# Performance work log

Hardware: AMD Instinct MI355X
Metric: run time of the kernel (lower is better)

The kernel has to match this reference:

```python
import jax
import jax.numpy as jnp
from jax import lax


D_MODEL = 1024
BATCH = 32
SEQ = 2048
DEPTH = 4

GRID_W = 64
CTX_LEN = 256
CONV_W = 256
GMLP_W = 256
GMLP_GROUPS = 4
CHUNK = 128
N_Q_HEADS = 8
N_KV_HEADS = 2
HEAD_DIM = 64
Q_PER_KV = N_Q_HEADS // N_KV_HEADS
ATTN_W = N_Q_HEADS * HEAD_DIM
KV_W = N_KV_HEADS * HEAD_DIM
WINDOW = 128
BLOCK = 128
ROPE_BASE = 10000.0
N_BRANCH = 3
D_FF = 2816
N_MOD = 9
EPS = 1e-6
NEG_INF = -1e30

OFF_CB = 0
OFF_CC = OFF_CB + CONV_W
OFF_CH = OFF_CC + CONV_W
OFF_GU = OFF_CH + CONV_W
OFF_GV = OFF_GU + GMLP_W
OFF_Q = OFF_GV + GMLP_W
OFF_K = OFF_Q + ATTN_W
OFF_V = OFF_K + KV_W
OFF_GATE = OFF_V + KV_W
PROJ_W = OFF_GATE + N_BRANCH * D_MODEL


def rmsnorm(x, g):
    xf = x.astype(jnp.float32)
    y = xf * lax.rsqrt(jnp.mean(xf * xf, axis=-1, keepdims=True) + EPS)
    return (y * g.astype(jnp.float32)).astype(x.dtype)


def layernorm(x, g, b):
    xf = x.astype(jnp.float32)
    mu = jnp.mean(xf, axis=-1, keepdims=True)
    var = jnp.mean(jnp.square(xf - mu), axis=-1, keepdims=True)
    y = (xf - mu) * lax.rsqrt(var + EPS)
    return (y * g.astype(jnp.float32) + b.astype(jnp.float32)).astype(x.dtype)


def ada_in(t, g, shift, scale):
    return rmsnorm(t, g) * (1 + scale) + shift


def swiglu(z, w_in, w_out):
    a, u = jnp.split(z @ w_in, 2, axis=-1)
    return (jax.nn.silu(a) * u) @ w_out


def short_conv(z, w):
    zp = jnp.pad(z, ((0, 0), (1, 1), (0, 0)))
    return zp[:, :-2] * w[0] + zp[:, 1:-1] * w[1] + zp[:, 2:] * w[2]


def chunk_mlp(u, v, ln_g, ln_b, ws, bs):
    b, n, _ = u.shape
    u = jax.nn.gelu(u)
    v = layernorm(jax.nn.gelu(v), ln_g, ln_b)
    vc = v.reshape(b, n // CHUNK, CHUNK, GMLP_GROUPS, GMLP_W // GMLP_GROUPS)
    s = jnp.einsum('gpq,bcqgd->bcpgd', ws, vc) + bs.T[None, None, :, :, None]
    return u * s.reshape(b, n, GMLP_W)


def axial_rope(n, dtype):
    rows = n // GRID_W
    r, col = jnp.meshgrid(jnp.arange(rows), jnp.arange(GRID_W), indexing='ij')
    r = r.reshape(-1).astype(jnp.float32)
    col = col.reshape(-1).astype(jnp.float32)
    half = HEAD_DIM // 2
    inv = ROPE_BASE ** (-jnp.arange(0, half, 2, dtype=jnp.float32) / half)
    ang_r = r[:, None] * inv[None, :]
    ang_c = col[:, None] * inv[None, :]
    ang = jnp.concatenate([ang_r, ang_r, ang_c, ang_c], axis=-1)
    return jnp.cos(ang).astype(dtype), jnp.sin(ang).astype(dtype)


def apply_rope(x, cos, sin):
    xs = x.reshape(x.shape[:-1] + (2, 2, HEAD_DIM // 4))
    rot = jnp.stack([-xs[..., 1, :], xs[..., 0, :]], axis=-2).reshape(x.shape)
    return x * cos[None, :, None, :] + rot * sin[None, :, None, :]


def head_q(proj, q_g):
    q = proj[..., OFF_Q:OFF_K].reshape(proj.shape[:2] + (N_Q_HEADS, HEAD_DIM))
    return rmsnorm(q, q_g)


def head_kv(pkv, k_g):
    shp = pkv.shape[:2] + (N_KV_HEADS, HEAD_DIM)
    k = rmsnorm(pkv[..., :KV_W].reshape(shp), k_g)
    v = pkv[..., KV_W:].reshape(shp)
    return k, v


def windowed_attention(q, k, v, kc, vc, sink):
    b, n = q.shape[:2]
    nb = n // BLOCK
    scale = HEAD_DIM ** -0.5
    qb = q.reshape(b, nb, BLOCK, N_KV_HEADS, Q_PER_KV, HEAD_DIM).transpose(1, 0, 2, 3, 4, 5)
    pad = ((0, 0), (BLOCK, BLOCK), (0, 0), (0, 0))
    kp = jnp.pad(k, pad).reshape(b, nb + 2, BLOCK, N_KV_HEADS, HEAD_DIM)
    vp = jnp.pad(v, pad).reshape(b, nb + 2, BLOCK, N_KV_HEADS, HEAD_DIM)

    def band(t):
        return jnp.concatenate([t[:, :-2], t[:, 1:-1], t[:, 2:]], axis=2).transpose(1, 0, 2, 3, 4)

    ks, vs = band(kp), band(vp)
    blk = jnp.arange(nb)[:, None, None]
    qpos = blk * BLOCK + jnp.arange(BLOCK)[None, :, None]
    kpos = blk * BLOCK - BLOCK + jnp.arange(3 * BLOCK)[None, None, :]
    mask = (jnp.abs(kpos - qpos) <= WINDOW) & (kpos >= 0) & (kpos < n)
    sink_l = sink.astype(jnp.float32).reshape(1, N_KV_HEADS, Q_PER_KV, 1, 1)
    n_band = 3 * BLOCK

    def one_block(args):
        qblk, kblk, vblk, m = args
        s_lat = jnp.einsum('bqhgd,bkhd->bhgqk', qblk, kblk).astype(jnp.float32) * scale
        s_lat = jnp.where(m[None, None, None], s_lat, NEG_INF)
        s_ctx = jnp.einsum('bqhgd,bkhd->bhgqk', qblk, kc).astype(jnp.float32) * scale
        s_snk = jnp.broadcast_to(sink_l, s_lat.shape[:-1] + (1,))
        p = jax.nn.softmax(jnp.concatenate([s_lat, s_ctx, s_snk], axis=-1), axis=-1)
        p_lat = p[..., :n_band].astype(vblk.dtype)
        p_ctx = p[..., n_band:-1].astype(vblk.dtype)
        return (jnp.einsum('bhgqk,bkhd->bqhgd', p_lat, vblk)
                + jnp.einsum('bhgqk,bkhd->bqhgd', p_ctx, vc))

    o = lax.map(one_block, (qb, ks, vs, mask))
    return o.transpose(1, 0, 2, 3, 4, 5).reshape(b, n, ATTN_W)


def context_attention(q, k, v, sink):
    b, n = q.shape[:2]
    scale = HEAD_DIM ** -0.5
    qg = q.reshape(b, n, N_KV_HEADS, Q_PER_KV, HEAD_DIM)
    s = jnp.einsum('bqhgd,bkhd->bhgqk', qg, k).astype(jnp.float32) * scale
    s_snk = jnp.broadcast_to(sink.astype(jnp.float32).reshape(1, N_KV_HEADS, Q_PER_KV, 1, 1), s.shape[:-1] + (1,))
    p = jax.nn.softmax(jnp.concatenate([s, s_snk], axis=-1), axis=-1)[..., :-1].astype(v.dtype)
    return jnp.einsum('bhgqk,bkhd->bqhgd', p, v).reshape(b, n, ATTN_W)


def mixer_merge(proj, y_attn, conv_w, ln_g, ln_b, ws, bs, b_gate, w_bc, w_bg, w_ba, w_o):
    y_conv = proj[..., OFF_CB:OFF_CC] * short_conv(proj[..., OFF_CC:OFF_CH] * proj[..., OFF_CH:OFF_GU], conv_w)
    y_gmlp = chunk_mlp(proj[..., OFF_GU:OFF_GV], proj[..., OFF_GV:OFF_Q], ln_g, ln_b, ws, bs)
    gates = jax.nn.sigmoid(proj[..., OFF_GATE:].reshape(proj.shape[:2] + (N_BRANCH, D_MODEL)) + b_gate)
    merged = (gates[..., 0, :] * (y_conv @ w_bc)
              + gates[..., 1, :] * (y_gmlp @ w_bg)
              + gates[..., 2, :] * (y_attn @ w_ba))
    return merged @ w_o


def setup_inputs(seed: int = 0) -> dict:
    key = jax.random.key(seed)
    ks = jax.random.split(key, 24)

    def nrm(k, shape, scale):
        return jax.random.normal(k, shape, jnp.float32) * scale

    L = DEPTH
    return {
        'x': nrm(ks[0], (BATCH, SEQ, D_MODEL), 1.0),
        'c': nrm(ks[1], (BATCH, D_MODEL), 1.0),
        'ctx': nrm(ks[2], (BATCH, CTX_LEN, D_MODEL), 1.0),
        'c_ctx': nrm(ks[3], (D_MODEL,), 1.0),
        'w_mod': nrm(ks[4], (L, D_MODEL, N_MOD * D_MODEL), 0.5 * D_MODEL ** -0.5),
        'b_mod': nrm(ks[5], (L, N_MOD * D_MODEL), 0.02),
        'norm_g': 1.0 + nrm(ks[6], (L, 3, D_MODEL), 0.02),
        'ffn_w_in': nrm(ks[7], (L, 2, D_MODEL, 2 * D_FF), D_MODEL ** -0.5),
        'ffn_w_out': nrm(ks[8], (L, 2, D_FF, D_MODEL), D_FF ** -0.5),
        'w_in': nrm(ks[9], (L, D_MODEL, PROJ_W), D_MODEL ** -0.5),
        'b_gate': nrm(ks[10], (L, N_BRANCH, D_MODEL), 0.02),
        'conv_w': nrm(ks[11], (L, 3, CONV_W), 3 ** -0.5),
        'gmlp_ln_g': 1.0 + nrm(ks[12], (L, GMLP_W), 0.02),
        'gmlp_ln_b': nrm(ks[13], (L, GMLP_W), 0.02),
        'gmlp_ws': nrm(ks[14], (L, GMLP_GROUPS, CHUNK, CHUNK), CHUNK ** -0.5),
        'gmlp_bs': 1.0 + nrm(ks[15], (L, GMLP_GROUPS, CHUNK), 0.02),
        'q_norm_g': 1.0 + nrm(ks[16], (L, HEAD_DIM), 0.02),
        'k_norm_g': 1.0 + nrm(ks[17], (L, HEAD_DIM), 0.02),
        'attn_sink': nrm(ks[18], (L, N_Q_HEADS), 0.5),
        'w_branch_conv': nrm(ks[19], (L, CONV_W, D_MODEL), CONV_W ** -0.5),
        'w_branch_gmlp': nrm(ks[20], (L, GMLP_W, D_MODEL), GMLP_W ** -0.5),
        'w_branch_attn': nrm(ks[21], (L, ATTN_W, D_MODEL), ATTN_W ** -0.5),
        'w_out': nrm(ks[22], (L, D_MODEL, D_MODEL), D_MODEL ** -0.5),
    }


def reference(x, c, ctx, c_ctx, w_mod, b_mod, norm_g, ffn_w_in, ffn_w_out, w_in, b_gate, conv_w,
              gmlp_ln_g, gmlp_ln_b, gmlp_ws, gmlp_bs, q_norm_g, k_norm_g, attn_sink,
              w_branch_conv, w_branch_gmlp, w_branch_attn, w_out):
    bsz, n, _ = x.shape
    cos, sin = axial_rope(n, x.dtype)
    sc = jax.nn.silu(c)
    scc = jax.nn.silu(c_ctx)
    h, hc = x, ctx
    for l in range(DEPTH):
        last = l == DEPTH - 1
        mx = (sc @ w_mod[l] + b_mod[l]).reshape(bsz, 1, N_MOD, D_MODEL)
        mc = (scc @ w_mod[l] + b_mod[l]).reshape(N_MOD, D_MODEL)
        branch = (conv_w[l], gmlp_ln_g[l], gmlp_ln_b[l], gmlp_ws[l], gmlp_bs[l], b_gate[l],
                  w_branch_conv[l], w_branch_gmlp[l], w_branch_attn[l], w_out[l])

        h = h + 0.5 * mx[:, :, 2] * swiglu(ada_in(h, norm_g[l, 0], mx[:, :, 0], mx[:, :, 1]), ffn_w_in[l, 0], ffn_w_out[l, 0])
        hc = hc + 0.5 * mc[2] * swiglu(ada_in(hc, norm_g[l, 0], mc[0], mc[1]), ffn_w_in[l, 0], ffn_w_out[l, 0])

        zx = ada_in(h, norm_g[l, 1], mx[:, :, 3], mx[:, :, 4])
        zc = ada_in(hc, norm_g[l, 1], mc[3], mc[4])
        px = zx @ w_in[l]
        qx = apply_rope(head_q(px, q_norm_g[l]), cos, sin)
        kx, vx = head_kv(px[..., OFF_K:OFF_GATE], k_norm_g[l])
        kx = apply_rope(kx, cos, sin)
        if last:
            kc, vc = head_kv(zc @ w_in[l][:, OFF_K:OFF_GATE], k_norm_g[l])
        else:
            pc = zc @ w_in[l]
            kc, vc = head_kv(pc[..., OFF_K:OFF_GATE], k_norm_g[l])
        ya = windowed_attention(qx, kx, vx, kc, vc, attn_sink[l])
        h = h + mx[:, :, 5] * mixer_merge(px, ya, *branch)
        if not last:
            yc = context_attention(head_q(pc, q_norm_g[l]), kc, vc, attn_sink[l])
            hc = hc + mc[5] * mixer_merge(pc, yc, *branch)

        h = h + 0.5 * mx[:, :, 8] * swiglu(ada_in(h, norm_g[l, 2], mx[:, :, 6], mx[:, :, 7]), ffn_w_in[l, 1], ffn_w_out[l, 1])
        if not last:
            hc = hc + 0.5 * mc[8] * swiglu(ada_in(hc, norm_g[l, 2], mc[6], mc[7]), ffn_w_in[l, 1], ffn_w_out[l, 1])
    return h
```

## Files before the change

kernel.hip:

```cpp
#include <hip/hip_runtime.h>
#include <hip/hip_cooperative_groups.h>
#include <cstdio>
namespace cg = cooperative_groups;

#ifndef MK_SINGLE
#define MK_SINGLE 1
#endif

#define LAS __attribute__((address_space(3)))
typedef unsigned short bf16_t;
typedef short bf16x8 __attribute__((ext_vector_type(8)));
typedef short bf16x4 __attribute__((ext_vector_type(4)));
typedef float f32x4 __attribute__((ext_vector_type(4)));
typedef unsigned u32x4 __attribute__((ext_vector_type(4)));
typedef unsigned u32x2 __attribute__((ext_vector_type(2)));
typedef float f32x2 __attribute__((ext_vector_type(2)));

constexpr int D = 1024, NB = 32, SEQ = 2048, NL = 4, CTXL = 256, DFF = 2816, PROJ = 5120, NMOD = 9;
constexpr int T_LAT = NB * SEQ, T_CTX = NB * CTXL, T_ALL = T_LAT + T_CTX;
constexpr int H_LAT = T_LAT / 2, H_CTX = T_CTX / 2, TH = H_LAT + H_CTX;
constexpr int TILES_H = TH / 256, TILES_HL = H_LAT / 256;
constexpr int OFF_CB = 0, OFF_CC = 256, OFF_CH = 512, OFF_GU = 768, OFF_GV = 1024, OFF_Q = 1280, OFF_K = 1792, OFF_V = 1920, OFF_GATE = 2048;
constexpr float EPS = 1e-6f;
constexpr float LOG2E = 1.4426950408889634f;
// ... 47 lines not shown
struct RowMap { size_t row0; int is_ctx; int modrow; };
__device__ __forceinline__ RowMap map_row(int u) {
    const int s = u / TH, v = u - s * TH; RowMap r;
    if (v < H_LAT) { r.row0 = (size_t)s * H_LAT + v; r.is_ctx = 0; r.modrow = (int)(r.row0 >> 11); }
    else { r.row0 = (size_t)s * H_CTX + (v - H_LAT); r.is_ctx = 1; r.modrow = 32; }
    return r;
}

namespace pg8 {
constexpr int BM = 256, BK = 64, HALF = 128, HTB = HALF * BK * 2, STAGE_BYTES = 8 * HTB, NXCD = 8, WGM = 8;
__device__ __forceinline__ int lds_byte(int r, int c) { const int st = (r >> 4) * 2 + (c >> 5), rr = r & 15, cc = c & 31, ob = rr * 64 + cc * 2; return st * 1024 + (ob ^ (((ob >> 9) & 1) << 5)); }
__device__ __forceinline__ void stage_rc(int b, int& R, int& C) { const int st = b / 1024, sb = b % 1024, swz = sb ^ (((sb >> 9) & 1) << 5); R = (st >> 1) * 16 + swz / 64; C = (st & 1) * 32 + (swz % 64) / 2; }
__device__ __forceinline__ int perm32(int rho) { const int n = rho >> 4, i = rho & 15; return 8 * (i >> 2) + 4 * n + (i & 3); }

struct Unit { int pm, pn; };
struct Gemm { const bf16_t* A; int lda; const bf16_t* Bt; int ldb; int M, N, K; };

struct StaticOrder {
    int nM, nN, nwg, G, c;
    __device__ void init(int M, int N, int G_, int c_) { nM = M / BM; nN = N / BM; nwg = nM * nN; G = G_; c = c_; }
    __device__ bool next(int i, Unit& u) const {
        const long L = (long)i * G + c; if (L >= nwg) return false;
        int wgid = (int)L; { const int q = nwg / NXCD, r = nwg % NXCD, xcd = wgid % NXCD, off = wgid / NXCD; wgid = (xcd < r ? xcd * (q + 1) : r * (q + 1) + (xcd - r) * q) + off; }
        const int nig = WGM * nN, gid = wgid / nig, fm = gid * WGM, gsz = (nM - fm) < WGM ? (nM - fm) : WGM;
        u.pm = fm + ((wgid % nig) % gsz); u.pn = (wgid % nig) / gsz; return true;
    }
};

template <class Epi>
__device__ __forceinline__ void gemm_phase(LAS unsigned char* lds, const Gemm g, const Epi& E) {
    const int tid = tid_opaque(), wid = __builtin_amdgcn_readfirstlane(tid >> 6), lane = tid & 63, wr = wid >> 2, wc = wid & 3, fr = lane & 15, fq = lane >> 4;
    const int K = g.K, nt = K / BK;
    StaticOrder S; S.init(g.M, g.N, (int)gridDim.x, bid_opaque());
    unsigned voffA[2], voffB[2];
#pragma unroll
    for (int i = 0; i < 2; ++i) { int R, C; stage_rc(tid * 16 + i * 8192, R, C); const int Rb = Epi::PERM ? ((R & ~31) + perm32(R & 31)) : R;
        voffA[i] = (unsigned)(R * g.lda + C) * 2u; voffB[i] = (unsigned)(Rb * g.ldb + C) * 2u; }
    const size_t kstep = (size_t)(BK * 2);
    const size_t hstepA = (size_t)HALF * g.lda * 2, hstepB = (size_t)HALF * g.ldb * 2;
    const size_t tstepA = 2 * hstepA, tstepB = 2 * hstepB;
    const unsigned ldsw = (unsigned)wid * 1024u;
    const int aoff = lds_byte(wr * 64 + fr, fq * 8), boff = lds_byte(wc * 32 + fr, fq * 8);
#define PG8_SA(b, h) (((b) * 2 + (h)) * HTB)
#define PG8_SB(b, h) ((4 + (b) * 2 + (h)) * HTB)
#define PG8_STAGE(bufoff, gbase, voff) do { _Pragma("unroll") for (int _i = 0; _i < 2; ++_i) \
        __builtin_amdgcn_global_load_lds((const unsigned*)((const char*)(gbase) + (voff)[_i]), (LAS unsigned*)(lds + (bufoff) + ldsw + _i * 8192), 16, 0, 0); } while (0)
#define PG8_LDA(dst, b, h) do { _Pragma("unroll") for (int m = 0; m < 4; ++m) _Pragma("unroll") for (int k = 0; k < 2; ++k) dst[m][k] = *(const LAS bf16x8*)(lds + PG8_SA(b, h) + aoff + m * 2048 + k * 1024); } while (0)
#define PG8_LDB(dst, b, h) do { _Pragma("unroll") for (int n = 0; n < 2; ++n) _Pragma("unroll") for (int k = 0; k < 2; ++k) dst[n][k] = *(const LAS bf16x8*)(lds + PG8_SB(b, h) + boff + n * 2048 + k * 1024); } while (0)
// ... 105 lines not shown
    static constexpr bool PERM = true, MIDK = false;
    bf16_t* O; int ldc; const float* bias; int bias_col0;
    __device__ __forceinline__ void operator()(const f32x4 (&acc)[2][2][4][2], const Unit& u, int wr, int wc, int fr, int fq) const {
        const int row0 = u.pm * BM + wr * 64 + fr, col0 = u.pn * BM + wc * 32 + 8 * fq;
        const bool hb = (u.pn * BM >= bias_col0);
        f32x4 bv[2][2];
#pragma unroll
        for (int bj = 0; bj < 2; ++bj)
#pragma unroll
            for (int n = 0; n < 2; ++n) bv[bj][n] = hb ? *(const f32x4*)(bias + (col0 - bias_col0) + bj * HALF + 4 * n) : (f32x4){0.f, 0.f, 0.f, 0.f};
#pragma unroll
        for (int ai = 0; ai < 2; ++ai)
#pragma unroll
            for (int m = 0; m < 4; ++m) { bf16_t* rowp = O + (size_t)(row0 + ai * HALF + m * 16) * ldc + col0;
#pragma unroll
                for (int bj = 0; bj < 2; ++bj) { const f32x4 v0 = acc[ai][bj][m][0] + bv[bj][0], v1 = acc[ai][bj][m][1] + bv[bj][1];
                    u32x4 w; w.x = cvt_pk_bf16(v0[0], v0[1]); w.y = cvt_pk_bf16(v0[2], v0[3]); w.z = cvt_pk_bf16(v1[0], v1[1]); w.w = cvt_pk_bf16(v1[2], v1[3]);
                    *(u32x4*)(rowp + bj * HALF) = w; } }
    }
};
struct EpiResid {
    static constexpr bool PERM = true, MIDK = false;
    const float* x_lat; const float* x_ctx; bf16_t* hbuf; float* out; const float* mod; int gate_idx; float gscale; int tile0; int mode;
    template <int MODE> __device__ __forceinline__ void body(const f32x4 (&acc)[2][2][4][2], const Unit& u, int wr, int wc, int fr, int fq) const {
        const int urow0 = (tile0 + u.pm) * BM;
        const RowMap rm = map_row(urow0);
        const float* gp = mod + (size_t)rm.modrow * (NMOD * D) + gate_idx * D;
        const int rloc = wr * 64 + fr, col0 = u.pn * BM + wc * 32 + 8 * fq;
        const float* xs = (rm.is_ctx ? x_ctx : x_lat) + rm.row0 * D + col0;
        bf16_t* hb = hbuf + (size_t)urow0 * D + col0;
        float* ob = out + rm.row0 * D + col0;
// ... 23 lines not shown
                    }
                    __builtin_amdgcn_sched_barrier(0);
                }
        }
    }
    __device__ __forceinline__ void operator()(const f32x4 (&acc)[2][2][4][2], const Unit& u, int wr, int wc, int fr, int fq) const {
        if (mode == 1) body<1>(acc, u, wr, wc, fr, fq);
        else if (mode == 0) body<0>(acc, u, wr, wc, fr, fq);
        else body<2>(acc, u, wr, wc, fr, fq);
    }
};
struct EpiBranch {
    static constexpr bool PERM = true, MIDK = true;
    bf16_t* P;
    __device__ __forceinline__ u32x4 ld_raw(unsigned off) const { return *(const u32x4*)((const char*)P + (size_t)off * 2u); }
    __device__ __forceinline__ void to_e(const u32x4 w, float (&e)[8]) const {
        float x[8]; unpack8(w, x);
#pragma unroll
        for (int j = 0; j < 8; ++j) { const float v = fminf(fmaxf(x[j], -30.f), 30.f); e[j] = fast_exp2(-v * LOG2E); }
    }
    template <int WHICH> __device__ __forceinline__ void mid(f32x4 (&acc)[2][2][4][2], const Unit& u, int wr, int wc, int fr, int fq) const {
        unsigned base = (unsigned)(u.pm * BM + wr * 64 + fr) * PROJ + (unsigned)(u.pn * BM + wc * 32 + 8 * fq) + OFF_GATE + WHICH * D;
        asm volatile("" : "+v"(base));
#pragma unroll
        for (int ai = 0; ai < 2; ++ai)
#pragma unroll
            for (int mp = 0; mp < 2; ++mp) {
                u32x4 wa[2][2], wb[2][2];
#pragma unroll
                for (int mm = 0; mm < 2; ++mm)
#pragma unroll
                    for (int bj = 0; bj < 2; ++bj) { const unsigned o = base + (unsigned)(ai * HALF + (mp * 2 + mm) * 16) * PROJ + bj * HALF; wa[mm][bj] = ld_raw(o); wb[mm][bj] = ld_raw(o + D); }
                __builtin_amdgcn_sched_barrier(0);
#pragma unroll
                for (int mm = 0; mm < 2; ++mm)
#pragma unroll
                    for (int bj = 0; bj < 2; ++bj) { float ea[8], eb[8]; to_e(wa[mm][bj], ea); to_e(wb[mm][bj], eb);
#pragma unroll
                        for (int n = 0; n < 2; ++n)
#pragma unroll
                            for (int j = 0; j < 4; ++j) acc[ai][bj][mp * 2 + mm][n][j] *= (1.0f + eb[n * 4 + j]) * fast_rcp(1.0f + ea[n * 4 + j]); }
                __builtin_amdgcn_sched_barrier(0);
            }
    }
    __device__ __forceinline__ void operator()(const f32x4 (&acc)[2][2][4][2], const Unit& u, int wr, int wc, int fr, int fq) const {
        unsigned base = (unsigned)(u.pm * BM + wr * 64 + fr) * PROJ + (unsigned)(u.pn * BM + wc * 32 + 8 * fq);
        asm volatile("" : "+v"(base));
#pragma unroll
        for (int ai = 0; ai < 2; ++ai) {
            u32x4 w2[4][2];
#pragma unroll
            for (int m = 0; m < 4; ++m)
#pragma unroll
                for (int bj = 0; bj < 2; ++bj) w2[m][bj] = ld_raw(base + (unsigned)(ai * HALF + m * 16) * PROJ + bj * HALF + OFF_GATE + 2 * D);
            __builtin_amdgcn_sched_barrier(0);
#pragma unroll
            for (int m = 0; m < 4; ++m)
#pragma unroll
                for (int bj = 0; bj < 2; ++bj) { const unsigned o = base + (unsigned)(ai * HALF + m * 16) * PROJ + bj * HALF;
                    float e2[8], ov[8]; to_e(w2[m][bj], e2);
#pragma unroll
                    for (int n = 0; n < 2; ++n)
#pragma unroll
                        for (int j = 0; j < 4; ++j) ov[n * 4 + j] = acc[ai][bj][m][n][j] * fast_rcp(1.0f + e2[n * 4 + j]);
                    *(u32x4*)((char*)P + (size_t)o * 2u) = pack8(ov); }
            __builtin_amdgcn_sched_barrier(0);
        }
    }
};
}

__device__ __forceinline__ void tr_tile(LAS float* tl, const float* src, int ld_src, int k0, int c0, bf16_t* dst, int ld_dst, int n0, int dk0) {
    const int tid = tid_opaque();
    { const int n = tid & 63, kk = tid >> 6;
#pragma unroll
      for (int i = 0; i < 8; ++i) { const int k = kk + 8 * i; tl[k * 65 + n] = src[(size_t)(k0 + k) * ld_src + c0 + n]; } }
    __syncthreads();
    { const int k2 = (tid & 31) * 2, nn = tid >> 5;
#pragma unroll
// ... 61 lines not shown
                f32x4 w[4];
#pragma unroll
                for (int kk = 0; kk < 4; ++kk) w[kk] = *(const f32x4*)(wp + (size_t)(k + kk) * (NMOD * D));
#pragma unroll
                for (int i = 0; i < 5; ++i) { const int r = (i < 4) ? wid + 8 * i : 32; const f32x4 s = *(const LAS f32x4*)(sc + r * D + k);
                    a[i] += s[0] * w[0] + s[1] * w[1] + s[2] * w[2] + s[3] * w[3]; }
            }
            const f32x4 bv = *(const f32x4*)(p.in[I_BMOD] + (size_t)l * (NMOD * D) + n0);
#pragma unroll
            for (int i = 0; i < 5; ++i) { const int r = (i < 4) ? wid + 8 * i : 32; if (i < 4 || wid == 0) *(f32x4*)(MOD + ((size_t)l * 33 + r) * (NMOD * D) + n0) = a[i] + bv; }
        }
        __syncthreads();
    }
}

__device__ void phase_norm(const Params& p, int l, int j, bool from_inputs) {
    const int tid = tid_opaque(), wid = tid >> 6, lane = tid & 63;
    bf16_t* A = (bf16_t*)(p.ws + WS_A);
    const bf16_t* hbuf = (const bf16_t*)(p.ws + WS_H);
    const float* MOD = (const float*)(p.ws + WS_MOD) + (size_t)l * 33 * (NMOD * D);
    const float* ng = p.in[I_NORMG] + ((size_t)l * 3 + j) * D;
    for (int u = bid_opaque() * 8 + wid; u < T_ALL; u += gridDim.x * 8) {
        const RowMap rm = map_row(u);
        const float* sh = MOD + (size_t)rm.modrow * (NMOD * D) + (3 * j) * D; const float* sc = sh + D;
        f32x4 v[4]; float ss = 0.f;
        if (from_inputs) { const float* x = (rm.is_ctx ? p.in[I_CTX] : p.in[I_X]) + rm.row0 * D;
#pragma unroll
            for (int i = 0; i < 4; ++i) v[i] = *(const f32x4*)(x + i * 256 + lane * 4);
        } else { const bf16_t* x = hbuf + (size_t)u * D;
#pragma unroll
            for (int i = 0; i < 4; ++i) { const u32x2 w = *(const u32x2*)(x + i * 256 + lane * 4); v[i] = (f32x4){bf_lo(w.x), bf_hi(w.x), bf_lo(w.y), bf_hi(w.y)}; }
        }
#pragma unroll
        for (int i = 0; i < 4; ++i) ss += v[i][0] * v[i][0] + v[i][1] * v[i][1] + v[i][2] * v[i][2] + v[i][3] * v[i][3];
        ss = wave_sum(ss, lane);
        const float rstd = rsqrtf(ss * (1.0f / D) + EPS);
#pragma unroll
        for (int i = 0; i < 4; ++i) { const int k = i * 256 + lane * 4;
// ... 87 lines not shown
    { const bf16_t* qp = P + (size_t)(qrow0 + r0 + fr) * PROJ + OFF_Q + head * 64 + fq * 8;
#pragma unroll
      for (int nq = 0; nq < 4; ++nq)
#pragma unroll
          for (int ks = 0; ks < 2; ++ks) qf[nq][ks] = *(const bf16x8*)(qp + (size_t)nq * 16 * PROJ + ks * 32); }
    f32x4 o[4][4];
#pragma unroll
    for (int a = 0; a < 4; ++a)
#pragma unroll
        for (int b = 0; b < 4; ++b) o[a][b] = (f32x4){0.f, 0.f, 0.f, 0.f};
    const float snk = p.in[I_SINK][l * 8 + head] * LOG2E;
    float mrun[4], lrun[4];
#pragma unroll
    for (int nq = 0; nq < 4; ++nq) { mrun[nq] = snk; lrun[nq] = (fq == 0) ? 1.0f : 0.0f; }

    for (int sg = 0; sg < 4; ++sg) {
        int ntile, mask, t_lo = 0, vstride; const bf16_t* kb_; const bf16_t* vb_;
        if (sg < 3) {
            if (!lat) continue;
            const int kb = qb + sg - 1; if (kb < 0 || kb > 15) continue;
            kb_ = P + (size_t)(bl * SEQ + kb * 128) * PROJ + OFF_K + hk * 64; vb_ = vtl + kb * 128; vstride = SEQ; ntile = 4; mask = (sg == 0) ? 1 : (sg == 2) ? 2 : 0;
            if (sg == 0) t_lo = (r0 == 64) ? 2 : 0;
            if (sg == 2) ntile = (r0 == 0) ? 2 : 4;
        } else { kb_ = P + (size_t)crow0 * PROJ + OFF_K + hk * 64; vb_ = vtc; vstride = CTXL; ntile = 8; mask = 0; }
        for (int tt = t_lo; tt < ntile; ++tt) {
            const int t0 = tt * 32;
            bf16x8 kf[2][2];
            { const bf16_t* kp = kb_ + (size_t)(t0 + fr) * PROJ + fq * 8;
#pragma unroll
              for (int kb = 0; kb < 2; ++kb)
#pragma unroll
                  for (int ks = 0; ks < 2; ++ks) kf[kb][ks] = *(const bf16x8*)(kp + (size_t)kb * 16 * PROJ + ks * 32); }
            bf16x8 vf[4];
            { const bf16_t* vp = vb_ + (size_t)fr * vstride + t0 + fq * 4;
#pragma unroll
              for (int db = 0; db < 4; ++db) { const bf16x4 lo = *(const bf16x4*)(vp + (size_t)db * 16 * vstride), hi = *(const bf16x4*)(vp + (size_t)db * 16 * vstride + 16);
                  vf[db] = (bf16x8){lo[0], lo[1], lo[2], lo[3], hi[0], hi[1], hi[2], hi[3]}; } }
            f32x4 s[2][4];
#pragma unroll
            for (int kb = 0; kb < 2; ++kb)
#pragma unroll
                for (int nq = 0; nq < 4; ++nq) {
                    s[kb][nq] = __builtin_amdgcn_mfma_f32_16x16x32_bf16(kf[kb][0], qf[nq][0], (f32x4){0.f, 0.f, 0.f, 0.f}, 0, 0, 0);
                    s[kb][nq] = __builtin_amdgcn_mfma_f32_16x16x32_bf16(kf[kb][1], qf[nq][1], s[kb][nq], 0, 0, 0);
                }
            if (mask) {
#pragma unroll
                for (int kb = 0; kb < 2; ++kb)
#pragma unroll
                    for (int nq = 0; nq < 4; ++nq)
#pragma unroll
                        for (int j = 0; j < 4; ++j) { const int t = t0 + kb * 16 + fq * 4 + j, r = r0 + nq * 16 + fr;
                            const bool ok = (mask == 1) ? (t >= r) : (t <= r); if (!ok) s[kb][nq][j] = -1e30f; }
            }
            bf16x8 pf[4];
#pragma unroll
            for (int nq = 0; nq < 4; ++nq) {
                float mx = fmaxf(fmaxf(fmaxf(s[0][nq][0], s[0][nq][1]), fmaxf(s[0][nq][2], s[0][nq][3])), fmaxf(fmaxf(s[1][nq][0], s[1][nq][1]), fmaxf(s[1][nq][2], s[1][nq][3])));
                mx = fmaxf(mx, shx(mx, 16, lane)); mx = fmaxf(mx, shx(mx, 32, lane));
                const float mn = fmaxf(mrun[nq], mx), alpha = fast_exp2(mrun[nq] - mn); mrun[nq] = mn;
                float pv[8], ps = 0.f;
#pragma unroll
                for (int j = 0; j < 4; ++j) { pv[j] = fast_exp2(s[0][nq][j] - mn); pv[4 + j] = fast_exp2(s[1][nq][j] - mn); ps += pv[j] + pv[4 + j]; }
                lrun[nq] = lrun[nq] * alpha + ps;
                const u32x4 w = pack8(pv); pf[nq] = *(const bf16x8*)&w;
#pragma unroll
                for (int db = 0; db < 4; ++db) o[db][nq] *= alpha;
            }
#pragma unroll
            for (int db = 0; db < 4; ++db)
#pragma unroll
                for (int nq = 0; nq < 4; ++nq) o[db][nq] = __builtin_amdgcn_mfma_f32_16x16x32_bf16(vf[db], pf[nq], o[db][nq], 0, 0, 0);
        }
    }
#pragma unroll
    for (int nq = 0; nq < 4; ++nq) {
        float lt = lrun[nq]; lt += shx(lt, 16, lane); lt += shx(lt, 32, lane);
        const float inv = 1.0f / lt;
        bf16_t* yp = Y + (size_t)(qrow0 + r0 + nq * 16 + fr) * D + 512 + head * 64 + fq * 4;
#pragma unroll
        for (int db = 0; db < 4; ++db) { u32x2 w; w.x = cvt_pk_bf16(o[db][nq][0] * inv, o[db][nq][1] * inv); w.y = cvt_pk_bf16(o[db][nq][2] * inv, o[db][nq][3] * inv);
            *(u32x2*)(yp + db * 16) = w; }
    }
}

__device__ __forceinline__ void gmlp_conv_item(const Params& p, int l, int hs, int chunk, LAS unsigned char* lds) {
    const int tid = tid_opaque(), wid = tid >> 6, lane = tid & 63, fr = lane & 15, fq = lane >> 4;
    const bf16_t* P = (const bf16_t*)(p.ws + WS_R1);
    bf16_t* Y = (bf16_t*)(p.ws + WS_A) + (size_t)hs * TH * D;
// ... 13 lines not shown
            for (int e = 0; e < 8; ++e) acc[e] = c1[e] * h1[e] * (e < 4 ? wa[e & 3] : wb[e & 3]); }
          if (pos > 0) { float c0[8], h0[8]; unpack8(*(const u32x4*)(rp - PROJ + OFF_CC), c0); unpack8(*(const u32x4*)(rp - PROJ + OFF_CH), h0);
              const f32x4 wa = *(const f32x4*)(cw + cc), wb = *(const f32x4*)(cw + cc + 4);
#pragma unroll
              for (int e = 0; e < 8; ++e) acc[e] += c0[e] * h0[e] * (e < 4 ? wa[e & 3] : wb[e & 3]); }
          if (pos < n - 1) { float c2[8], h2[8]; unpack8(*(const u32x4*)(rp + PROJ + OFF_CC), c2); unpack8(*(const u32x4*)(rp + PROJ + OFF_CH), h2);
              const f32x4 wa = *(const f32x4*)(cw + 512 + cc), wb = *(const f32x4*)(cw + 512 + cc + 4);
#pragma unroll
              for (int e = 0; e < 8; ++e) acc[e] += c2[e] * h2[e] * (e < 4 ? wa[e & 3] : wb[e & 3]); }
#pragma unroll
          for (int e = 0; e < 8; ++e) acc[e] *= bv[e];
          *(u32x4*)(Y + (size_t)v * D + cc) = pack8(acc);
      } }
    { const float* lg = p.in[I_LNG] + l * 256 + 4 * lane; const float* lb = p.in[I_LNB] + l * 256 + 4 * lane;
      const f32x4 g4 = *(const f32x4*)lg, b4 = *(const f32x4*)lb;
      for (int i = 0; i < 16; ++i) {
          const int pt = wid * 16 + i;
          const u32x2 w = *(const u32x2*)(P + (size_t)(v0 + pt) * PROJ + OFF_GV + 4 * lane);
          float x[4] = {gelu_tanh(bf_lo(w.x)), gelu_tanh(bf_hi(w.x)), gelu_tanh(bf_lo(w.y)), gelu_tanh(bf_hi(w.y))};
          const float mu = wave_sum(x[0] + x[1] + x[2] + x[3], lane) * (1.0f / 256);
          float q = 0.f;
#pragma unroll
          for (int e = 0; e < 4; ++e) { x[e] -= mu; q += x[e] * x[e]; }
          const float rstd = rsqrtf(wave_sum(q, lane) * (1.0f / 256) + EPS);
#pragma unroll
          for (int e = 0; e < 4; ++e) { const float y = x[e] * rstd * g4[e] + b4[e]; vT[(4 * lane + e) * 136 + pt] = (bf16_t)(cvt_pk_bf16(y, 0.f) & 0xffffu); }
      } }
    __syncthreads();
    { const int g = wid >> 1, ph = wid & 1;
      const bf16_t* wsb = (const bf16_t*)(p.ws + WS_WT) + (size_t)l * W_LAYER + W_GWS + (size_t)g * 128 * 128;
      f32x4 acc[4][4];
#pragma unroll
      for (int a = 0; a < 4; ++a)
#pragma unroll
          for (int b = 0; b < 4; ++b) acc[a][b] = (f32x4){0.f, 0.f, 0.f, 0.f};
#pragma unroll
      for (int kk = 0; kk < 4; ++kk) {
          bf16x8 af[4], bfr[4];
#pragma unroll
          for (int db = 0; db < 4; ++db) af[db] = *(const LAS bf16x8*)(vT + (g * 64 + db * 16 + fr) * 136 + kk * 32 + fq * 8);
#pragma unroll
          for (int pb = 0; pb < 4; ++pb) bfr[pb] = *(const bf16x8*)(wsb + (size_t)((ph * 4 + pb) * 16 + fr) * 128 + kk * 32 + fq * 8);
#pragma unroll
          for (int db = 0; db < 4; ++db)
#pragma unroll
              for (int pb = 0; pb < 4; ++pb) acc[db][pb] = __builtin_amdgcn_mfma_f32_16x16x32_bf16(af[db], bfr[pb], acc[db][pb], 0, 0, 0);
      }
      const float* bs = p.in[I_GBS] + (size_t)l * 512 + g * 128;
#pragma unroll
      for (int pb = 0; pb < 4; ++pb) { const int pt = (ph * 4 + pb) * 16 + fr; const float bias = bs[pt];
          const bf16_t* up = P + (size_t)(v0 + pt) * PROJ + OFF_GU + g * 64 + fq * 4;
          bf16_t* yp = Y + (size_t)(v0 + pt) * D + 256 + g * 64 + fq * 4;
#pragma unroll
          for (int db = 0; db < 4; ++db) { const u32x2 w = *(const u32x2*)(up + db * 16);
              const float y0 = gelu_tanh(bf_lo(w.x)) * (acc[db][pb][0] + bias), y1 = gelu_tanh(bf_hi(w.x)) * (acc[db][pb][1] + bias);
              const float y2 = gelu_tanh(bf_lo(w.y)) * (acc[db][pb][2] + bias), y3 = gelu_tanh(bf_hi(w.y)) * (acc[db][pb][3] + bias);
              u32x2 ov; ov.x = cvt_pk_bf16(y0, y1); ov.y = cvt_pk_bf16(y2, y3); *(u32x2*)(yp + db * 16) = ov; } } }
    __syncthreads();
}

__device__ void phase_mixers(const Params& p, int l, int hs, LAS unsigned char* lds) {
#ifndef SKIP_ATTN
    for (int it = bid_opaque(); it < 576; it += gridDim.x) attn_item(p, l, hs, it);
#endif
    __builtin_amdgcn_sched_barrier(0);
#ifndef SKIP_GMLP
    for (int it = (bid_opaque() + (int)gridDim.x - 64) % (int)gridDim.x; it < 288; it += gridDim.x) gmlp_conv_item(p, l, hs, it, lds);
#endif
}

#define XB_TMO      128
#define XB_XCNT(j)  (256  + 64 * (j))
#define XB_XSUB(j)  (1280 + 64 * (j))
#define XB_XGEN(j)  (2304 + 64 * (j))
#define XB_TOP      3328
#define XB_TOPGEN   3392
#define XCD_BAR_WORDS 3456
#define XB_SPIN_CAP (1u << 22)
__device__ __forceinline__ unsigned xb_ld(unsigned* p)              { return __hip_atomic_load(p, __ATOMIC_RELAXED, __HIP_MEMORY_SCOPE_AGENT); }
__device__ __forceinline__ unsigned xb_add(unsigned* p, unsigned v) { return __hip_atomic_fetch_add(p, v, __ATOMIC_RELAXED, __HIP_MEMORY_SCOPE_AGENT); }
__device__ __forceinline__ unsigned xb_xcc_id() { return (unsigned)__builtin_amdgcn_s_getreg((3 << 11) | 20) & 0xFu; }
#define XB_SPIN(cond, bar) do { unsigned _sp = 0; while (cond) { __builtin_amdgcn_s_sleep(1); \
// ... 40 lines not shown
    }
    __syncthreads();
}

__device__ void run_phase(const Params& p, int ph, LAS unsigned char* lds) {
    if (ph == 0) {
#ifndef SKIP_SETUP
 phase_setup(p, lds);
#endif
 return; }
    const int q = ph - 1, l = q / 17, r = q % 17;
    const bf16_t* W = (const bf16_t*)(p.ws + WS_WT) + (size_t)l * W_LAYER;
    const float* MOD = (const float*)(p.ws + WS_MOD) + (size_t)l * 33 * (NMOD * D);
    bf16_t* HB = (bf16_t*)(p.ws + WS_H);
    const bool first = (l == 0 && r <= 2);
    bf16_t* A = (bf16_t*)(p.ws + WS_A); bf16_t* R1 = (bf16_t*)(p.ws + WS_R1);
    if (r == 0 || r == 3 || r == 14) {
#ifndef SKIP_NORM
 phase_norm(p, l, r == 0 ? 0 : (r == 3 ? 1 : 2), first);
#endif
 return; }
    if (r == 1 || r == 15) {
        const int j = (r == 1) ? 0 : 1;
        pg8::Gemm g{A, D, W + (j ? W_FIN1 : W_FIN0), D, T_ALL, 2 * DFF, D};
        pg8::EpiSwiglu E{R1};
#ifndef SKIP_UP
        pg8::gemm_phase(lds, g, E);
#endif
        return;
    }
    if (r == 2 || r == 16) {
        const int j = (r == 2) ? 0 : 1;
        pg8::Gemm g{R1, DFF, W + (j ? W_FOUT1 : W_FOUT0), DFF, T_ALL, D, DFF};
        pg8::EpiResid E{p.in[I_X], p.in[I_CTX], HB, p.out, MOD, j ? 8 : 2, 0.5f, 0, first ? 0 : ((l == NL - 1 && r == 16) ? 2 : 1)};
#ifndef SKIP_DOWN
        pg8::gemm_phase(lds, g, E);
#endif
        return;
    }
    const int hs = (r - 4) / 5, rr = (r - 4) % 5;
    if (rr == 0) { pg8::Gemm g{A + (size_t)hs * TH * D, D, W + W_WIN, D, TH, PROJ, D}; pg8::EpiBf16 E{R1, PROJ, p.in[I_BGATE] + (size_t)l * 3 * D, OFF_GATE};
#ifndef SKIP_PROJ
 pg8::gemm_phase(lds, g, E);
#endif
 return; }
    if (rr == 1) {
#ifndef SKIP_PREP
 phase_prep(p, l, lds);
#endif
 return; }
    if (rr == 2) {
#ifndef SKIP_MIX
 phase_mixers(p, l, hs, lds);
#endif
 return; }
    if (rr == 3) { pg8::Gemm g{A + (size_t)hs * TH * D, D, W + W_WB, D, TH, D, D}; pg8::EpiBranch E{R1};
#ifndef SKIP_BRANCH
 pg8::gemm_phase(lds, g, E);
#endif
 return; }
    { pg8::Gemm g{R1, PROJ, W + W_WO, D, TH, D, D}; pg8::EpiResid E{p.in[I_X], p.in[I_CTX], HB, p.out, MOD, 5, 1.0f, hs * TILES_H, 1};
#ifndef SKIP_OUT
 pg8::gemm_phase(lds, g, E);
#endif
 }
}

__global__ __launch_bounds__(512, 2) void fwd_megakernel(Params p) {
    extern __shared__ __attribute__((aligned(16))) unsigned char shm[];
    LAS unsigned char* lds = (LAS unsigned char*)shm;
#if MK_SINGLE
    volatile LAS unsigned* bst = (volatile LAS unsigned*)(lds + LDS_BYTES - 16);
    if (threadIdx.x == 0) { bst[0] = 0u; bst[1] = 0u; }
    __syncthreads();
    xcd_barrier_post((unsigned*)(p.ws + WS_BAR));
#endif
// ... 47 lines not shown
```

Baseline: 18.28 ms.

## Skip dead last-layer context work, precompute gate exps, pipeline attention loads

In the last layer, the context rows are no longer needed, so the second FFN, its norm, the branch and output GEMMs, and the context attention and gMLP items are skipped for those rows. The gate sigmoid denominators (1+exp) are now computed once in the projection epilogue and no longer in the branch GEMM mid-stage. The windowed attention loop is flattened into one band over 32-key tiles with a distance mask and register double-buffered K/V loads. The gMLP layernorm batches eight rows per wave reduction, and the work split between attention and gMLP items is rebalanced. Together these cut redundant FLOPs and latency stalls, at the cost of more register pressure and a higher risk of indexing errors.

```diff
diff --git a/kernel.hip b/kernel.hip
--- a/kernel.hip
+++ b/kernel.hip
@@ -85,16 +85,16 @@
 __device__ __forceinline__ int perm32(int rho) { const int n = rho >> 4, i = rho & 15; return 8 * (i >> 2) + 4 * n + (i & 3); }
 
 struct Unit { int pm, pn; };
-struct Gemm { const bf16_t* A; int lda; const bf16_t* Bt; int ldb; int M, N, K; };
+struct Gemm { const bf16_t* A; int lda; const bf16_t* Bt; int ldb; int M, N, K; int skip_ctx; };
 
 struct StaticOrder {
-    int nM, nN, nwg, G, c;
-    __device__ void init(int M, int N, int G_, int c_) { nM = M / BM; nN = N / BM; nwg = nM * nN; G = G_; c = c_; }
+    int nM, nN, nwg, G, c, skip;
+    __device__ void init(int M, int N, int G_, int c_, int skip_) { nM = M / BM; nN = N / BM; nwg = nM * nN; G = G_; c = c_; skip = skip_; }
     __device__ bool next(int i, Unit& u) const {
         const long L = (long)i * G + c; if (L >= nwg) return false;
         int wgid = (int)L; { const int q = nwg / NXCD, r = nwg % NXCD, xcd = wgid % NXCD, off = wgid / NXCD; wgid = (xcd < r ? xcd * (q + 1) : r * (q + 1) + (xcd - r) * q) + off; }
         const int nig = WGM * nN, gid = wgid / nig, fm = gid * WGM, gsz = (nM - fm) < WGM ? (nM - fm) : WGM;
-        u.pm = fm + ((wgid % nig) % gsz); u.pn = (wgid % nig) / gsz; return true;
+        u.pm = fm + ((wgid % nig) % gsz); u.pn = (wgid % nig) / gsz; if (skip && u.pm >= TILES_HL) u.pm += TILES_H - TILES_HL; return true;
     }
 };
 
@@ -102,7 +102,7 @@
 __device__ __forceinline__ void gemm_phase(LAS unsigned char* lds, const Gemm g, const Epi& E) {
     const int tid = tid_opaque(), wid = __builtin_amdgcn_readfirstlane(tid >> 6), lane = tid & 63, wr = wid >> 2, wc = wid & 3, fr = lane & 15, fq = lane >> 4;
     const int K = g.K, nt = K / BK;
-    StaticOrder S; S.init(g.M, g.N, (int)gridDim.x, bid_opaque());
+    StaticOrder S; S.init(g.M, g.N, (int)gridDim.x, bid_opaque(), g.skip_ctx);
     unsigned voffA[2], voffB[2];
 #pragma unroll
     for (int i = 0; i < 2; ++i) { int R, C; stage_rc(tid * 16 + i * 8192, R, C); const int Rb = Epi::PERM ? ((R & ~31) + perm32(R & 31)) : R;
@@ -238,7 +238,10 @@
 #pragma unroll
             for (int m = 0; m < 4; ++m) { bf16_t* rowp = O + (size_t)(row0 + ai * HALF + m * 16) * ldc + col0;
 #pragma unroll
-                for (int bj = 0; bj < 2; ++bj) { const f32x4 v0 = acc[ai][bj][m][0] + bv[bj][0], v1 = acc[ai][bj][m][1] + bv[bj][1];
+                for (int bj = 0; bj < 2; ++bj) { f32x4 v0 = acc[ai][bj][m][0] + bv[bj][0], v1 = acc[ai][bj][m][1] + bv[bj][1];
+                    if (hb) {
+#pragma unroll
+                        for (int j = 0; j < 4; ++j) { v0[j] = 1.0f + fast_exp2(-fminf(fmaxf(v0[j], -30.f), 30.f) * LOG2E); v1[j] = 1.0f + fast_exp2(-fminf(fmaxf(v1[j], -30.f), 30.f) * LOG2E); } }
                     u32x4 w; w.x = cvt_pk_bf16(v0[0], v0[1]); w.y = cvt_pk_bf16(v0[2], v0[3]); w.z = cvt_pk_bf16(v1[0], v1[1]); w.w = cvt_pk_bf16(v1[2], v1[3]);
                     *(u32x4*)(rowp + bj * HALF) = w; } }
     }
@@ -292,11 +295,7 @@
     static constexpr bool PERM = true, MIDK = true;
     bf16_t* P;
     __device__ __forceinline__ u32x4 ld_raw(unsigned off) const { return *(const u32x4*)((const char*)P + (size_t)off * 2u); }
-    __device__ __forceinline__ void to_e(const u32x4 w, float (&e)[8]) const {
-        float x[8]; unpack8(w, x);
-#pragma unroll
-        for (int j = 0; j < 8; ++j) { const float v = fminf(fmaxf(x[j], -30.f), 30.f); e[j] = fast_exp2(-v * LOG2E); }
-    }
+    __device__ __forceinline__ void to_e(const u32x4 w, float (&e)[8]) const { unpack8(w, e); }
     template <int WHICH> __device__ __forceinline__ void mid(f32x4 (&acc)[2][2][4][2], const Unit& u, int wr, int wc, int fr, int fq) const {
         unsigned base = (unsigned)(u.pm * BM + wr * 64 + fr) * PROJ + (unsigned)(u.pn * BM + wc * 32 + 8 * fq) + OFF_GATE + WHICH * D;
         asm volatile("" : "+v"(base));
@@ -317,7 +316,7 @@
 #pragma unroll
                         for (int n = 0; n < 2; ++n)
 #pragma unroll
-                            for (int j = 0; j < 4; ++j) acc[ai][bj][mp * 2 + mm][n][j] *= (1.0f + eb[n * 4 + j]) * fast_rcp(1.0f + ea[n * 4 + j]); }
+                            for (int j = 0; j < 4; ++j) acc[ai][bj][mp * 2 + mm][n][j] *= eb[n * 4 + j] * fast_rcp(ea[n * 4 + j]); }
                 __builtin_amdgcn_sched_barrier(0);
             }
     }
@@ -340,7 +339,7 @@
 #pragma unroll
                     for (int n = 0; n < 2; ++n)
 #pragma unroll
-                        for (int j = 0; j < 4; ++j) ov[n * 4 + j] = acc[ai][bj][m][n][j] * fast_rcp(1.0f + e2[n * 4 + j]);
+                        for (int j = 0; j < 4; ++j) ov[n * 4 + j] = acc[ai][bj][m][n][j] * fast_rcp(e2[n * 4 + j]);
                     *(u32x4*)((char*)P + (size_t)o * 2u) = pack8(ov); }
             __builtin_amdgcn_sched_barrier(0);
         }
@@ -432,7 +431,7 @@
     }
 }
 
-__device__ void phase_norm(const Params& p, int l, int j, bool from_inputs) {
+__device__ void phase_norm(const Params& p, int l, int j, bool from_inputs, bool skip_ctx) {
     const int tid = tid_opaque(), wid = tid >> 6, lane = tid & 63;
     bf16_t* A = (bf16_t*)(p.ws + WS_A);
     const bf16_t* hbuf = (const bf16_t*)(p.ws + WS_H);
@@ -440,6 +439,7 @@
     const float* ng = p.in[I_NORMG] + ((size_t)l * 3 + j) * D;
     for (int u = bid_opaque() * 8 + wid; u < T_ALL; u += gridDim.x * 8) {
         const RowMap rm = map_row(u);
+        if (skip_ctx && rm.is_ctx) continue;
         const float* sh = MOD + (size_t)rm.modrow * (NMOD * D) + (3 * j) * D; const float* sc = sh + D;
         f32x4 v[4]; float ss = 0.f;
         if (from_inputs) { const float* x = (rm.is_ctx ? p.in[I_CTX] : p.in[I_X]) + rm.row0 * D;
@@ -557,28 +557,27 @@
 #pragma unroll
     for (int nq = 0; nq < 4; ++nq) { mrun[nq] = snk; lrun[nq] = (fq == 0) ? 1.0f : 0.0f; }
 
-    for (int sg = 0; sg < 4; ++sg) {
-        int ntile, mask, t_lo = 0, vstride; const bf16_t* kb_; const bf16_t* vb_;
-        if (sg < 3) {
-            if (!lat) continue;
-            const int kb = qb + sg - 1; if (kb < 0 || kb > 15) continue;
-            kb_ = P + (size_t)(bl * SEQ + kb * 128) * PROJ + OFF_K + hk * 64; vb_ = vtl + kb * 128; vstride = SEQ; ntile = 4; mask = (sg == 0) ? 1 : (sg == 2) ? 2 : 0;
-            if (sg == 0) t_lo = (r0 == 64) ? 2 : 0;
-            if (sg == 2) ntile = (r0 == 0) ? 2 : 4;
-        } else { kb_ = P + (size_t)crow0 * PROJ + OFF_K + hk * 64; vb_ = vtc; vstride = CTXL; ntile = 8; mask = 0; }
-        for (int tt = t_lo; tt < ntile; ++tt) {
-            const int t0 = tt * 32;
-            bf16x8 kf[2][2];
-            { const bf16_t* kp = kb_ + (size_t)(t0 + fr) * PROJ + fq * 8;
-#pragma unroll
-              for (int kb = 0; kb < 2; ++kb)
-#pragma unroll
-                  for (int ks = 0; ks < 2; ++ks) kf[kb][ks] = *(const bf16x8*)(kp + (size_t)kb * 16 * PROJ + ks * 32); }
-            bf16x8 vf[4];
-            { const bf16_t* vp = vb_ + (size_t)fr * vstride + t0 + fq * 4;
-#pragma unroll
-              for (int db = 0; db < 4; ++db) { const bf16x4 lo = *(const bf16x4*)(vp + (size_t)db * 16 * vstride), hi = *(const bf16x4*)(vp + (size_t)db * 16 * vstride + 16);
-                  vf[db] = (bf16x8){lo[0], lo[1], lo[2], lo[3], hi[0], hi[1], hi[2], hi[3]}; } }
+    int lo = 0, nb = 0;
+    if (lat) { lo = (qb == 0) ? 4 : (r0 >> 5); const int hi = (qb == 15) ? 8 : (r0 == 0 ? 10 : 12); nb = hi - lo; }
+    const int ntot = nb + 8;
+    const bf16_t* kband = P + (ptrdiff_t)(bl * SEQ + (qb - 1) * 128) * PROJ + OFF_K + hk * 64 + (size_t)fr * PROJ + fq * 8;
+    const bf16_t* kctx = P + (size_t)crow0 * PROJ + OFF_K + hk * 64 + (size_t)fr * PROJ + fq * 8;
+    const bf16_t* vband = vtl + (ptrdiff_t)((qb - 1) * 128) + (size_t)fr * SEQ + fq * 4;
+    const bf16_t* vctx = vtc + (size_t)fr * CTXL + fq * 4;
+    bf16x8 kf[2][2]; bf16x4 vlo[4], vhi[4];
+#define ATT_LOAD(i_, KF, VLO, VHI) do { const int _i = (i_); const bool _b = _i < nb; \
+        const bf16_t* _kp = _b ? kband + (size_t)(lo + _i) * 32 * PROJ : kctx + (size_t)(_i - nb) * 32 * PROJ; \
+        const bf16_t* _vp = _b ? vband + (lo + _i) * 32 : vctx + (_i - nb) * 32; const int _vs = _b ? SEQ : CTXL; \
+        _Pragma("unroll") for (int kb = 0; kb < 2; ++kb) _Pragma("unroll") for (int ks = 0; ks < 2; ++ks) KF[kb][ks] = *(const bf16x8*)(_kp + (size_t)kb * 16 * PROJ + ks * 32); \
+        _Pragma("unroll") for (int db = 0; db < 4; ++db) { VLO[db] = *(const bf16x4*)(_vp + (size_t)db * 16 * _vs); VHI[db] = *(const bf16x4*)(_vp + (size_t)db * 16 * _vs + 16); } } while (0)
+    ATT_LOAD(0, kf, vlo, vhi);
+    for (int i = 0; i < ntot; ++i) {
+        bf16x8 kfn[2][2]; bf16x4 vlon[4], vhin[4];
+        const int inx = (i + 1 < ntot) ? i + 1 : i;
+        ATT_LOAD(inx, kfn, vlon, vhin);
+        {
+            const int bt = lo + i;
+            const bool mask = (i < nb) && (bt < 4 || bt >= 8);
             f32x4 s[2][4];
 #pragma unroll
             for (int kb = 0; kb < 2; ++kb)
@@ -593,8 +592,8 @@
 #pragma unroll
                     for (int nq = 0; nq < 4; ++nq)
 #pragma unroll
-                        for (int j = 0; j < 4; ++j) { const int t = t0 + kb * 16 + fq * 4 + j, r = r0 + nq * 16 + fr;
-                            const bool ok = (mask == 1) ? (t >= r) : (t <= r); if (!ok) s[kb][nq][j] = -1e30f; }
+                        for (int j = 0; j < 4; ++j) { const int dlt = (bt * 32 - 128 + kb * 16 + fq * 4 + j) - (r0 + nq * 16 + fr);
+                            if (dlt > 128 || dlt < -128) s[kb][nq][j] = -1e30f; }
             }
             bf16x8 pf[4];
 #pragma unroll
@@ -611,11 +610,18 @@
                 for (int db = 0; db < 4; ++db) o[db][nq] *= alpha;
             }
 #pragma unroll
-            for (int db = 0; db < 4; ++db)
-#pragma unroll
-                for (int nq = 0; nq < 4; ++nq) o[db][nq] = __builtin_amdgcn_mfma_f32_16x16x32_bf16(vf[db], pf[nq], o[db][nq], 0, 0, 0);
-        }
-    }
+            for (int db = 0; db < 4; ++db) { const bf16x8 vf = (bf16x8){vlo[db][0], vlo[db][1], vlo[db][2], vlo[db][3], vhi[db][0], vhi[db][1], vhi[db][2], vhi[db][3]};
+#pragma unroll
+                for (int nq = 0; nq < 4; ++nq) o[db][nq] = __builtin_amdgcn_mfma_f32_16x16x32_bf16(vf, pf[nq], o[db][nq], 0, 0, 0); }
+        }
+#pragma unroll
+        for (int kb = 0; kb < 2; ++kb)
+#pragma unroll
+            for (int ks = 0; ks < 2; ++ks) kf[kb][ks] = kfn[kb][ks];
+#pragma unroll
+        for (int db = 0; db < 4; ++db) { vlo[db] = vlon[db]; vhi[db] = vhin[db]; }
+    }
+#undef ATT_LOAD
 #pragma unroll
     for (int nq = 0; nq < 4; ++nq) {
         float lt = lrun[nq]; lt += shx(lt, 16, lane); lt += shx(lt, 32, lane);
@@ -659,17 +665,31 @@
       } }
     { const float* lg = p.in[I_LNG] + l * 256 + 4 * lane; const float* lb = p.in[I_LNB] + l * 256 + 4 * lane;
       const f32x4 g4 = *(const f32x4*)lg, b4 = *(const f32x4*)lb;
-      for (int i = 0; i < 16; ++i) {
-          const int pt = wid * 16 + i;
-          const u32x2 w = *(const u32x2*)(P + (size_t)(v0 + pt) * PROJ + OFF_GV + 4 * lane);
-          float x[4] = {gelu_tanh(bf_lo(w.x)), gelu_tanh(bf_hi(w.x)), gelu_tanh(bf_lo(w.y)), gelu_tanh(bf_hi(w.y))};
-          const float mu = wave_sum(x[0] + x[1] + x[2] + x[3], lane) * (1.0f / 256);
-          float q = 0.f;
-#pragma unroll
-          for (int e = 0; e < 4; ++e) { x[e] -= mu; q += x[e] * x[e]; }
-          const float rstd = rsqrtf(wave_sum(q, lane) * (1.0f / 256) + EPS);
-#pragma unroll
-          for (int e = 0; e < 4; ++e) { const float y = x[e] * rstd * g4[e] + b4[e]; vT[(4 * lane + e) * 136 + pt] = (bf16_t)(cvt_pk_bf16(y, 0.f) & 0xffffu); }
+#pragma unroll
+      for (int hb = 0; hb < 2; ++hb) {
+          u32x2 w[8]; float x[8][4], sm[8], qv[8];
+#pragma unroll
+          for (int i = 0; i < 8; ++i) w[i] = *(const u32x2*)(P + (size_t)(v0 + wid * 16 + hb * 8 + i) * PROJ + OFF_GV + 4 * lane);
+#pragma unroll
+          for (int i = 0; i < 8; ++i) { x[i][0] = gelu_tanh(bf_lo(w[i].x)); x[i][1] = gelu_tanh(bf_hi(w[i].x)); x[i][2] = gelu_tanh(bf_lo(w[i].y)); x[i][3] = gelu_tanh(bf_hi(w[i].y));
+              sm[i] = (x[i][0] + x[i][1]) + (x[i][2] + x[i][3]); }
+#pragma unroll
+          for (int st = 1; st < 64; st <<= 1)
+#pragma unroll
+              for (int i = 0; i < 8; ++i) sm[i] += shx(sm[i], st, lane);
+#pragma unroll
+          for (int i = 0; i < 8; ++i) { const float mu = sm[i] * (1.0f / 256); float q = 0.f;
+#pragma unroll
+              for (int e = 0; e < 4; ++e) { x[i][e] -= mu; q += x[i][e] * x[i][e]; }
+              qv[i] = q; }
+#pragma unroll
+          for (int st = 1; st < 64; st <<= 1)
+#pragma unroll
+              for (int i = 0; i < 8; ++i) qv[i] += shx(qv[i], st, lane);
+#pragma unroll
+          for (int i = 0; i < 8; ++i) { const float rstd = rsqrtf(qv[i] * (1.0f / 256) + EPS); const int pt = wid * 16 + hb * 8 + i;
+#pragma unroll
+              for (int e = 0; e < 4; ++e) { const float y = x[i][e] * rstd * g4[e] + b4[e]; vT[(4 * lane + e) * 136 + pt] = (bf16_t)(cvt_pk_bf16(y, 0.f) & 0xffffu); } }
       } }
     __syncthreads();
     { const int g = wid >> 1, ph = wid & 1;
@@ -692,25 +712,33 @@
               for (int pb = 0; pb < 4; ++pb) acc[db][pb] = __builtin_amdgcn_mfma_f32_16x16x32_bf16(af[db], bfr[pb], acc[db][pb], 0, 0, 0);
       }
       const float* bs = p.in[I_GBS] + (size_t)l * 512 + g * 128;
-#pragma unroll
-      for (int pb = 0; pb < 4; ++pb) { const int pt = (ph * 4 + pb) * 16 + fr; const float bias = bs[pt];
+      u32x2 uw[4][4]; float bias[4];
+#pragma unroll
+      for (int pb = 0; pb < 4; ++pb) { const int pt = (ph * 4 + pb) * 16 + fr; bias[pb] = bs[pt];
           const bf16_t* up = P + (size_t)(v0 + pt) * PROJ + OFF_GU + g * 64 + fq * 4;
+#pragma unroll
+          for (int db = 0; db < 4; ++db) uw[pb][db] = *(const u32x2*)(up + db * 16); }
+#pragma unroll
+      for (int pb = 0; pb < 4; ++pb) { const int pt = (ph * 4 + pb) * 16 + fr;
           bf16_t* yp = Y + (size_t)(v0 + pt) * D + 256 + g * 64 + fq * 4;
 #pragma unroll
-          for (int db = 0; db < 4; ++db) { const u32x2 w = *(const u32x2*)(up + db * 16);
-              const float y0 = gelu_tanh(bf_lo(w.x)) * (acc[db][pb][0] + bias), y1 = gelu_tanh(bf_hi(w.x)) * (acc[db][pb][1] + bias);
-              const float y2 = gelu_tanh(bf_lo(w.y)) * (acc[db][pb][2] + bias), y3 = gelu_tanh(bf_hi(w.y)) * (acc[db][pb][3] + bias);
+          for (int db = 0; db < 4; ++db) { const u32x2 w = uw[pb][db];
+              const float y0 = gelu_tanh(bf_lo(w.x)) * (acc[db][pb][0] + bias[pb]), y1 = gelu_tanh(bf_hi(w.x)) * (acc[db][pb][1] + bias[pb]);
+              const float y2 = gelu_tanh(bf_lo(w.y)) * (acc[db][pb][2] + bias[pb]), y3 = gelu_tanh(bf_hi(w.y)) * (acc[db][pb][3] + bias[pb]);
               u32x2 ov; ov.x = cvt_pk_bf16(y0, y1); ov.y = cvt_pk_bf16(y2, y3); *(u32x2*)(yp + db * 16) = ov; } } }
     __syncthreads();
 }
 
-__device__ void phase_mixers(const Params& p, int l, int hs, LAS unsigned char* lds) {
+__device__ void phase_mixers(const Params& p, int l, int hs, LAS unsigned char* lds, bool skip_ctx) {
+    const int n_attn = skip_ctx ? 512 : 576, n_gmlp = skip_ctx ? 256 : 288;
 #ifndef SKIP_ATTN
-    for (int it = bid_opaque(); it < 576; it += gridDim.x) attn_item(p, l, hs, it);
+    for (int it = bid_opaque(); it < n_attn; it += gridDim.x) attn_item(p, l, hs, it);
 #endif
     __builtin_amdgcn_sched_barrier(0);
 #ifndef SKIP_GMLP
-    for (int it = (bid_opaque() + (int)gridDim.x - 64) % (int)gridDim.x; it < 288; it += gridDim.x) gmlp_conv_item(p, l, hs, it, lds);
+    { const int G = (int)gridDim.x; int n3 = n_attn - 2 * G; n3 = n3 < 0 ? 0 : (n3 > G / 2 ? G / 2 : n3);
+      const int b = bid_opaque();
+      if (b >= n3) for (int it = b - n3; it < n_gmlp; it += G - n3) gmlp_conv_item(p, l, hs, it, lds); }
 #endif
 }
 
@@ -781,15 +809,17 @@
     const float* MOD = (const float*)(p.ws + WS_MOD) + (size_t)l * 33 * (NMOD * D);
     bf16_t* HB = (bf16_t*)(p.ws + WS_H);
     const bool first = (l == 0 && r <= 2);
+    const bool lastl = (l == NL - 1);
     bf16_t* A = (bf16_t*)(p.ws + WS_A); bf16_t* R1 = (bf16_t*)(p.ws + WS_R1);
     if (r == 0 || r == 3 || r == 14) {
 #ifndef SKIP_NORM
- phase_norm(p, l, r == 0 ? 0 : (r == 3 ? 1 : 2), first);
+ phase_norm(p, l, r == 0 ? 0 : (r == 3 ? 1 : 2), first, lastl && r == 14);
 #endif
  return; }
     if (r == 1 || r == 15) {
         const int j = (r == 1) ? 0 : 1;
-        pg8::Gemm g{A, D, W + (j ? W_FIN1 : W_FIN0), D, T_ALL, 2 * DFF, D};
+        const int sk = (lastl && j == 1) ? 1 : 0;
+        pg8::Gemm g{A, D, W + (j ? W_FIN1 : W_FIN0), D, sk ? T_LAT : T_ALL, 2 * DFF, D, sk};
         pg8::EpiSwiglu E{R1};
 #ifndef SKIP_UP
         pg8::gemm_phase(lds, g, E);
@@ -798,7 +828,8 @@
     }
     if (r == 2 || r == 16) {
         const int j = (r == 2) ? 0 : 1;
-        pg8::Gemm g{R1, DFF, W + (j ? W_FOUT1 : W_FOUT0), DFF, T_ALL, D, DFF};
+        const int sk = (lastl && j == 1) ? 1 : 0;
+        pg8::Gemm g{R1, DFF, W + (j ? W_FOUT1 : W_FOUT0), DFF, sk ? T_LAT : T_ALL, D, DFF, sk};
         pg8::EpiResid E{p.in[I_X], p.in[I_CTX], HB, p.out, MOD, j ? 8 : 2, 0.5f, 0, first ? 0 : ((l == NL - 1 && r == 16) ? 2 : 1)};
 #ifndef SKIP_DOWN
         pg8::gemm_phase(lds, g, E);
@@ -806,7 +837,7 @@
         return;
     }
     const int hs = (r - 4) / 5, rr = (r - 4) % 5;
-    if (rr == 0) { pg8::Gemm g{A + (size_t)hs * TH * D, D, W + W_WIN, D, TH, PROJ, D}; pg8::EpiBf16 E{R1, PROJ, p.in[I_BGATE] + (size_t)l * 3 * D, OFF_GATE};
+    if (rr == 0) { pg8::Gemm g{A + (size_t)hs * TH * D, D, W + W_WIN, D, TH, PROJ, D, 0}; pg8::EpiBf16 E{R1, PROJ, p.in[I_BGATE] + (size_t)l * 3 * D, OFF_GATE};
 #ifndef SKIP_PROJ
  pg8::gemm_phase(lds, g, E);
 #endif
@@ -818,15 +849,15 @@
  return; }
     if (rr == 2) {
 #ifndef SKIP_MIX
- phase_mixers(p, l, hs, lds);
+ phase_mixers(p, l, hs, lds, lastl);
 #endif
  return; }
-    if (rr == 3) { pg8::Gemm g{A + (size_t)hs * TH * D, D, W + W_WB, D, TH, D, D}; pg8::EpiBranch E{R1};
+    if (rr == 3) { pg8::Gemm g{A + (size_t)hs * TH * D, D, W + W_WB, D, lastl ? H_LAT : TH, D, D, 0}; pg8::EpiBranch E{R1};
 #ifndef SKIP_BRANCH
  pg8::gemm_phase(lds, g, E);
 #endif
  return; }
-    { pg8::Gemm g{R1, PROJ, W + W_WO, D, TH, D, D}; pg8::EpiResid E{p.in[I_X], p.in[I_CTX], HB, p.out, MOD, 5, 1.0f, hs * TILES_H, 1};
+    { pg8::Gemm g{R1, PROJ, W + W_WO, D, lastl ? H_LAT : TH, D, D, 0}; pg8::EpiResid E{p.in[I_X], p.in[I_CTX], HB, p.out, MOD, 5, 1.0f, hs * TILES_H, 1};
 #ifndef SKIP_OUT
  pg8::gemm_phase(lds, g, E);
 #endif
```

New measurement: 17.74 ms. -2.9%, faster.
